# Performance work log

Measured on AMD Instinct MI355X. Metric: run time of the kernel, lower is better.

The kernel has to match this reference:

```python
import math
import jax, jax.numpy as jnp
from jax import lax

D_MODEL = 2048
BATCH = 4
SEQ = 2048
DEPTH = 4
DEC_BATCH = 128
DEC_SEQ = 8

N_AB = (DEPTH + 1) // 2
N_C = DEPTH // 2
HEAD = 64
W_A = D_MODEL // 2
H_A = W_A // HEAD
LORA_W = 64
LORA_A = 64
LORA_G = 160
COLS_A = 3 * W_A + LORA_W + LORA_A + LORA_G
W_B = D_MODEL // 2
N_BLK_B = W_B // HEAD
CONV_W = 4
LRU_C = 8.0
COLS_AB = COLS_A + 2 * W_B
W_C = D_MODEL
GRP_C = 16
N_GRP_C = W_C // GRP_C
P_C = 64
D_FF = 5632
D_PLE = 256
RMS_EPS = 1e-6
GN_EPS = 64e-5


def rmsnorm(x, g):
    xf = x.astype(jnp.float32)
    y = xf * lax.rsqrt(jnp.mean(xf * xf, axis=-1, keepdims=True) + RMS_EPS)
    return (y * g.astype(jnp.float32)).astype(x.dtype)


def swiglu(h, wg, wu, wd):
    return (jax.nn.silu(h @ wg) * (h @ wu)) @ wd


def _linear_combine(e1, e2):
    a1, b1 = e1
    a2, b2 = e2
    return (a1 * a2, a2 * b1 + b2)


def _complex_linear_combine(e1, e2):
    a1r, a1i, b1r, b1i = e1
    a2r, a2i, b2r, b2i = e2
    return (a2r * a1r - a2i * a1i, a2r * a1i + a2i * a1r,
            a2r * b1r - a2i * b1i + b2r, a2r * b1i + a2i * b1r + b2i)


def rwkv7_mix(za, shift_prev, wkv0, mu, w0, w2, a0, a2, g2, k_k, k_a, r_k, lnx_g, lnx_b):
    f32 = jnp.float32
    bsz, t = za.shape[0], za.shape[1]
    za = za.astype(f32)
    zprev = jnp.concatenate([shift_prev[:, None, :].astype(f32), za[:, :-1]], axis=1)
    zs = za + (zprev - za) * mu.astype(f32)
    r, k, v, xw, xa, xg = jnp.split(
        zs, [W_A, 2 * W_A, 3 * W_A, 3 * W_A + LORA_W, 3 * W_A + LORA_W + LORA_A], axis=-1)
    w_log = -jax.nn.softplus(-(w0 + jnp.tanh(xw) @ w2)) - 0.5
    decay = jnp.exp(-jnp.exp(w_log))
    a = jax.nn.sigmoid(a0 + xa @ a2)
    g = jax.nn.sigmoid(xg) @ g2
    kk = k * k_k
    k = k * (1.0 + (a - 1.0) * k_a)
    heads = lambda u: u.reshape(bsz, t, H_A, HEAD)
    kk = heads(kk)
    kk = kk / jnp.maximum(jnp.sqrt(jnp.sum(kk * kk, axis=-1, keepdims=True)), 1e-12)
    r, k, v, decay, a = heads(r), heads(k), heads(v), heads(decay), heads(a)

    def step(S, inp):
        r_t, w_t, k_t, v_t, kk_t, a_t = inp
        sa = jnp.einsum('bhij,bhj->bhi', S, -kk_t)
        S = (S * w_t[:, :, None, :] + sa[..., None] * (kk_t * a_t)[:, :, None, :]
             + v_t[..., None] * k_t[:, :, None, :])
        return S, jnp.einsum('bhij,bhj->bhi', S, r_t)

    tmaj = lambda u: jnp.swapaxes(u, 0, 1)
    s_last, y = lax.scan(step, wkv0.astype(f32), tuple(tmaj(u) for u in (r, decay, k, v, kk, a)))
    y = tmaj(y)
    mu_y = jnp.mean(y, axis=-1, keepdims=True)
    var = jnp.mean(jnp.square(y - mu_y), axis=-1, keepdims=True)
    yn = ((y - mu_y) * lax.rsqrt(var + GN_EPS)).reshape(bsz, t, W_A) * lnx_g + lnx_b
    bonus = (jnp.sum(r * k * r_k, axis=-1, keepdims=True) * v).reshape(bsz, t, W_A)
    return (yn + bonus) * g, s_last, za[:, -1]


def rglru_mix(xb, gb, h0, conv_buf, conv_w, conv_b, wa, ba, wx, bx, lam):
    f32 = jnp.float32
    bsz, t = xb.shape[0], xb.shape[1]
    xpad = jnp.concatenate([conv_buf.astype(f32), xb.astype(f32)], axis=1)
    xc = conv_b.astype(f32)
    for j in range(CONV_W):
        xc = xc + xpad[:, j:j + t] * conv_w[j]
    blk = xc.reshape(bsz, t, N_BLK_B, HEAD)
    gate_r = jax.nn.sigmoid(jnp.einsum('btnh,nhk->btnk', blk, wa).reshape(bsz, t, W_B) + ba)
    gate_i = jax.nn.sigmoid(jnp.einsum('btnh,nhk->btnk', blk, wx).reshape(bsz, t, W_B) + bx)
    log_a = -LRU_C * gate_r * jax.nn.softplus(-lam)
    a = jnp.exp(log_a)
    b = jnp.sqrt(-jnp.expm1(2.0 * log_a)) * (gate_i * xc)
    b = b.at[:, 0].add(a[:, 0] * h0.astype(f32))
    _, h = lax.associative_scan(_linear_combine, (a, b), axis=1)
    y = h * jax.nn.gelu(gb.astype(f32))
    return y, h[:, -1], xpad[:, xpad.shape[1] - (CONV_W - 1):]


def s5_mix(u, h0_re, h0_im, a_re, a_im, log_dt, b_re, b_im, c_re, c_im, d_skip, w_glu, b_glu):
    f32 = jnp.float32
    bsz, t = u.shape[0], u.shape[1]
    uf = u.astype(f32)
    ug = uf.reshape(bsz, t, N_GRP_C, GRP_C)
    a_re = a_re.astype(f32)
    a_im = a_im.astype(f32)
    dt = jnp.exp(log_dt.astype(f32))[:, None]
    mag = jnp.exp(dt * a_re)
    ab_re, ab_im = mag * jnp.cos(dt * a_im), mag * jnp.sin(dt * a_im)
    den = a_re * a_re + a_im * a_im
    f_re = ((ab_re - 1.0) * a_re + ab_im * a_im) / den
    f_im = (ab_im * a_re - (ab_re - 1.0) * a_im) / den
    bb_re = f_re[..., None] * b_re - f_im[..., None] * b_im
    bb_im = f_re[..., None] * b_im + f_im[..., None] * b_re
    bu_re = jnp.einsum('btgc,gpc->btgp', ug, bb_re)
    bu_im = jnp.einsum('btgc,gpc->btgp', ug, bb_im)
    h0_re = h0_re.astype(f32)
    h0_im = h0_im.astype(f32)
    bu_re = bu_re.at[:, 0].add(ab_re * h0_re - ab_im * h0_im)
    bu_im = bu_im.at[:, 0].add(ab_re * h0_im + ab_im * h0_re)
    shp = (1, t, N_GRP_C, P_C)
    _, _, h_re, h_im = lax.associative_scan(
        _complex_linear_combine,
        (jnp.broadcast_to(ab_re, shp), jnp.broadcast_to(ab_im, shp), bu_re, bu_im), axis=1)
    y = (jnp.einsum('btgp,gcp->btgc', h_re, c_re)
         - jnp.einsum('btgp,gcp->btgc', h_im, c_im)).reshape(bsz, t, W_C) + d_skip * uf
    z = jax.nn.gelu(y)
    return z * jax.nn.sigmoid(z @ w_glu + b_glu), h_re[:, -1], h_im[:, -1]


def trunk(x, p, st_wkv, st_shift, st_h, st_conv, st_cre, st_cim, w):
    new_wkv, new_shift, new_h, new_conv, new_cre, new_cim = [], [], [], [], [], []
    for l in range(DEPTH):
        j = l // 2
        x = x + 0.5 * swiglu(rmsnorm(x, w['norm_ffn1'][l]), w['ffn1_wg'][l], w['ffn1_wu'][l], w['ffn1_wd'][l])
        hmix = rmsnorm(x, w['norm_mix'][l])
        if l % 2 == 0:
            z = hmix @ w['w_in_ab'][j]
            za, zbx, zbg = jnp.split(z, [COLS_A, COLS_A + W_B], axis=-1)
            ya, s_wkv, s_shift = rwkv7_mix(
                za, st_shift[j], st_wkv[j], w['mu_a'][j], w['w0_a'][j], w['w2_a'][j], w['a0_a'][j],
                w['a2_a'][j], w['g2_a'][j], w['kk_a'][j], w['ka_a'][j], w['rk_a'][j],
                w['lnx_g'][j], w['lnx_b'][j])
            yb, s_h, s_conv = rglru_mix(
                zbx, zbg, st_h[j], st_conv[j], w['conv_w_b'][j], w['conv_b_b'][j], w['wa_b'][j],
                w['ba_b'][j], w['wx_b'][j], w['bx_b'][j], w['lam_b'][j])
            x = x + jnp.concatenate([ya, yb], axis=-1).astype(x.dtype) @ w['w_out_ab'][j]
            new_wkv.append(s_wkv)
            new_shift.append(s_shift)
            new_h.append(s_h)
            new_conv.append(s_conv)
        else:
            yc, s_re, s_im = s5_mix(
                hmix, st_cre[j], st_cim[j], w['a_re_c'][j], w['a_im_c'][j], w['log_dt_c'][j],
                w['b_re_c'][j], w['b_im_c'][j], w['c_re_c'][j], w['c_im_c'][j], w['d_c'][j],
                w['w_glu_c'][j], w['b_glu_c'][j])
            x = x + yc.astype(x.dtype)
            new_cre.append(s_re)
            new_cim.append(s_im)
        x = x + 0.5 * swiglu(rmsnorm(x, w['norm_ffn2'][l]), w['ffn2_wg'][l], w['ffn2_wu'][l], w['ffn2_wd'][l])
        gate = jax.nn.sigmoid(rmsnorm(x, w['norm_ple'][l]) @ w['ple_gate'][l])
        x = x + gate * (p[l] @ w['ple_proj'][l])
    y = rmsnorm(x, w['final_norm'])
    stk = lambda lst, ref: jnp.stack(lst).astype(ref.dtype)
    return y, (stk(new_wkv, st_wkv), stk(new_shift, st_shift), stk(new_h, st_h),
               stk(new_conv, st_conv), stk(new_cre, st_cre), stk(new_cim, st_cim))


def setup_inputs(seed: int = 0) -> dict:
    key = jax.random.key(seed)
    keys = jax.random.split(key, 96)
    counter = [0]
    f32 = jnp.float32

    def nk():
        k = keys[counter[0]]
        counter[0] += 1
        return k

    nrm = lambda shape, scale: jax.random.normal(nk(), shape, f32) * scale
    gain = lambda shape: 1.0 + 0.01 * jax.random.normal(nk(), shape, f32)
    unif = lambda shape, lo, hi: jax.random.uniform(nk(), shape, f32, lo, hi)

    d = {}
    d['x_prompt'] = nrm((BATCH, SEQ, D_MODEL), 1.0)
    d['x_sample'] = nrm((DEC_BATCH, DEC_SEQ, D_MODEL), 1.0)
    d['state_a_wkv'] = nrm((N_AB, DEC_BATCH, H_A, HEAD, HEAD), 0.5)
    d['state_a_shift'] = nrm((N_AB, DEC_BATCH, COLS_A), 1.0)
    d['state_b_h'] = nrm((N_AB, DEC_BATCH, W_B), 0.5)
    d['state_b_conv'] = nrm((N_AB, DEC_BATCH, CONV_W - 1, W_B), 1.0)
    d['state_c_re'] = nrm((N_C, DEC_BATCH, N_GRP_C, P_C), 0.1)
    d['state_c_im'] = nrm((N_C, DEC_BATCH, N_GRP_C, P_C), 0.1)
    d['p_prompt'] = nrm((DEPTH, BATCH, SEQ, D_PLE), 1.0)
    d['p_sample'] = nrm((DEPTH, DEC_BATCH, DEC_SEQ, D_PLE), 1.0)
    d['norm_ffn1'] = gain((DEPTH, D_MODEL))
    d['ffn1_wg'] = nrm((DEPTH, D_MODEL, D_FF), D_MODEL ** -0.5)
    d['ffn1_wu'] = nrm((DEPTH, D_MODEL, D_FF), D_MODEL ** -0.5)
    d['ffn1_wd'] = nrm((DEPTH, D_FF, D_MODEL), D_FF ** -0.5)
    d['norm_mix'] = gain((DEPTH, D_MODEL))
    d['norm_ffn2'] = gain((DEPTH, D_MODEL))
    d['ffn2_wg'] = nrm((DEPTH, D_MODEL, D_FF), D_MODEL ** -0.5)
    d['ffn2_wu'] = nrm((DEPTH, D_MODEL, D_FF), D_MODEL ** -0.5)
    d['ffn2_wd'] = nrm((DEPTH, D_FF, D_MODEL), D_FF ** -0.5)
    d['norm_ple'] = gain((DEPTH, D_MODEL))
    d['ple_gate'] = nrm((DEPTH, D_MODEL, D_MODEL), D_MODEL ** -0.5)
    d['ple_proj'] = nrm((DEPTH, D_PLE, D_MODEL), D_PLE ** -0.5)
    d['w_in_ab'] = nrm((N_AB, D_MODEL, COLS_AB), D_MODEL ** -0.5)
    d['mu_a'] = unif((N_AB, COLS_A), 0.0, 1.0)
# ... rest of the reference not shown
```

## Files before the change

kernel.hip:

```cpp
#include <hip/hip_runtime.h>
#include <cstdio>
#include <cstdint>
namespace pg8 {
#define PG8_LAS __attribute__((address_space(3)))
typedef unsigned short bf16_t;
typedef short bf16x8 __attribute__((ext_vector_type(8)));
typedef float f32x4 __attribute__((ext_vector_type(4)));
typedef unsigned u32x4 __attribute__((ext_vector_type(4)));
constexpr int BM = 256, BK = 64, HALF = 128, HTB = HALF * BK * 2  , STAGE_BYTES = 8 * HTB, NXCD = 8, WGM = 8;

__host__ __device__ __forceinline__ int lds_byte(int r, int c) { const int st = (r >> 4) * 2 + (c >> 5), rr = r & 15, cc = c & 31, ob = rr * 64 + cc * 2; return st * 1024 + (ob ^ (((ob >> 9) & 1) << 5)); }
__host__ __device__ __forceinline__ void stage_rc(int b, int& R, int& C) { const int st = b / 1024, sb = b % 1024, swz = sb ^ (((sb >> 9) & 1) << 5); R = (st >> 1) * 16 + swz / 64; C = (st & 1) * 32 + (swz % 64) / 2; }
__host__ __device__ __forceinline__ int perm32(int rho) { const int n = rho >> 4, i = rho & 15; return 8 * (i >> 2) + 4 * n + (i & 3); }

struct Unit { int pm, pn; };
struct Gemm { const bf16_t* A; const bf16_t* Bt; int M, N, K; };

struct StaticOrder {
    int nM, nN, nwg, G, c;
    __host__ __device__ void init(int M, int N, int G_, int c_) { nM = M / BM; nN = N / BM; nwg = nM * nN; G = G_; c = c_; }
    __host__ __device__ bool next(int i, Unit& u) const {
        const long L = (long)i * G + c; if (L >= nwg) return false;
        int wgid = (int)L; { const int q = nwg / NXCD, r = nwg % NXCD, xcd = wgid % NXCD, off = wgid / NXCD; wgid = (xcd < r ? xcd * (q + 1) : r * (q + 1) + (xcd - r) * q) + off; }
        const int nig = WGM * nN, gid = wgid / nig, fm = gid * WGM, gsz = (nM - fm) < WGM ? (nM - fm) : WGM;
// ... 265 lines not shown
DI float softplus_acc(float x) { return x > 20.f ? x : log1pf(expf(x)); }
#define XB_TMO      128
#define XB_XCNT(j)  (256  + 64 * (j))
#define XB_XSUB(j)  (1280 + 64 * (j))
#define XB_XGEN(j)  (2304 + 64 * (j))
#define XB_TOP      3328
#define XB_TOPGEN   3392
#define XCD_BAR_WORDS 3456
#define XB_SPIN_CAP (1u << 18)

__device__ __forceinline__ unsigned xb_ld(unsigned* p)              { return __hip_atomic_load(p, __ATOMIC_RELAXED, __HIP_MEMORY_SCOPE_AGENT); }
__device__ __forceinline__ unsigned xb_add(unsigned* p, unsigned v) { return __hip_atomic_fetch_add(p, v, __ATOMIC_RELAXED, __HIP_MEMORY_SCOPE_AGENT); }
__device__ __forceinline__ unsigned xb_xcc_id() { return (unsigned)__builtin_amdgcn_s_getreg((3 << 11) | 20) & 0xFu; }
#define XB_SPIN(cond, bar) do { unsigned _sp = 0; while (cond) { __builtin_amdgcn_s_sleep(1); \
    if ((++_sp & 255u) == 0u) { if (xb_ld(&(bar)[XB_TMO])) break; if (_sp > XB_SPIN_CAP) { atomicAdd(&(bar)[XB_TMO], 1u); break; } } } } while (0)

struct XcdBarrier {
    unsigned* bar; unsigned x;
    volatile LAS unsigned* st;
};

__device__ __forceinline__ XcdBarrier xcd_barrier_post(unsigned* bar, volatile LAS unsigned* st) {
    XcdBarrier b; b.bar = bar; b.x = xb_xcc_id(); b.st = st;
    if (threadIdx.x == 0) (void)xb_add(&bar[XB_XCNT(b.x)], 1u);
    return b;
}
__device__ __forceinline__ void xcd_barrier_complete(unsigned* bar, unsigned x, unsigned& nloc, unsigned& nx) {
    const unsigned G = gridDim.x * gridDim.y * gridDim.z;
    unsigned sum, cnt, mine, sp = 0u;
    for (;;) {
        sum = 0u; cnt = 0u; mine = 0u;
#pragma unroll
        for (unsigned j = 0; j < 16; ++j) { const unsigned c = xb_ld(&bar[XB_XCNT(j)]); sum += c; cnt += (c > 0u) ? 1u : 0u; mine = (j == x) ? c : mine; }
        if (sum == G) break;
        __builtin_amdgcn_s_sleep(1);
        if ((++sp & 255u) == 0u) { if (xb_ld(&bar[XB_TMO])) break; if (sp > XB_SPIN_CAP) { atomicAdd(&bar[XB_TMO], 1u); break; } }
    }
    nloc = mine > 0u ? mine : 1u; nx = cnt > 0u ? cnt : 1u;
}

__device__ __forceinline__ void xcd_barrier(const XcdBarrier& b) {
    asm volatile("s_waitcnt vmcnt(0)" ::: "memory");
    __syncthreads();
    if (threadIdx.x == 0) {
        unsigned* bar = b.bar;
        __builtin_amdgcn_s_waitcnt(0);
        unsigned nloc = b.st[0], nx = b.st[1];
        if (nloc == 0u) { xcd_barrier_complete(bar, b.x, nloc, nx); b.st[0] = nloc; b.st[1] = nx; }
        const unsigned old = xb_add(&bar[XB_XSUB(b.x)], 1u);
        const unsigned gen = old / nloc;
        if (old + 1u == (gen + 1u) * nloc) {
            __builtin_amdgcn_fence(__ATOMIC_RELEASE, "agent");
            asm volatile("s_waitcnt vmcnt(0)" ::: "memory");
            const unsigned og = xb_add(&bar[XB_TOP], 1u);
            const unsigned tg = og / nx;
            if (og + 1u == (tg + 1u) * nx) xb_add(&bar[XB_TOPGEN], 1u);
            else XB_SPIN(xb_ld(&bar[XB_TOPGEN]) == tg, bar);
            __builtin_amdgcn_fence(__ATOMIC_ACQUIRE, "agent");
            xb_add(&bar[XB_XGEN(b.x)], 1u);
            asm volatile("s_waitcnt vmcnt(0)" ::: "memory");
        } else {
            XB_SPIN(xb_ld(&bar[XB_XGEN(b.x)]) == gen, bar);
            __builtin_amdgcn_fence(__ATOMIC_ACQUIRE, "agent");
            asm volatile("s_waitcnt vmcnt(0)" ::: "memory");
        }
    }
    __syncthreads();
}
struct Args { const float* in[53]; float* out; unsigned char* ws; };
struct KArgsT { const GAS float* in_[53]; GAS float* out_; GAS unsigned char* ws_; };
typedef const __attribute__((address_space(4))) KArgsT* KA;
#define INP(k) ((const float*)a->in_[k])
#define OUTP ((float*)a->out_)
#define WSP ((unsigned char*)a->ws_)
#define FRESH(p) asm volatile("" : "+s"(p))
struct Frame {
    LAS unsigned char* lds;
    volatile LAS unsigned* MISC;
    gu32* ctl;
    int tid, lane, wave, vcu, G, gw, NGW;
};
DI void refresh(Frame& F) { int t = threadIdx.x; asm volatile("" : "+v"(t)); F.tid = t; F.lane = t & 63; F.wave = __builtin_amdgcn_readfirstlane(t >> 6); F.gw = F.vcu * NWAVES + F.wave; }

DI void tr_item(const float* W, int ldw, int k0, int n0, bf16* WT, int dstK, int drow0, const float* ksc, LAS float* scr, int lane) {
#pragma unroll 8
    for (int i = 0; i < 32; ++i) { const int kk = 2 * i + (lane >> 5); float v = W[(size_t)(k0 + kk) * ldw + n0 + (lane & 31)]; if (ksc) v *= ksc[k0 + kk]; scr[kk * 33 + (lane & 31)] = v; }
    LDS_WAIT(); asm volatile("" ::: "memory");
    const int c = lane & 7;
#pragma unroll
    for (int j = 0; j < 4; ++j) { const int n = (lane >> 3) + 8 * j; const LAS float* s = scr + (8 * c) * 33 + n;
        v4u o; o.x = pk2(s[0 * 33], s[1 * 33]); o.y = pk2(s[2 * 33], s[3 * 33]); o.z = pk2(s[4 * 33], s[5 * 33]); o.w = pk2(s[6 * 33], s[7 * 33]);
        *(v4u*)(WT + (size_t)(drow0 + n) * dstK + k0 + 8 * c) = o; }
    LDS_WAIT(); asm volatile("" ::: "memory");
}
DI void s5_coef(KA a, int j, int g, int p, float& abr, float& abi, float& fr, float& fi) {
    const int ix = (j * 128 + g) * 64 + p; const float are = INP(42)[ix], aim = INP(43)[ix], dt = expf(INP(44)[j * 128 + g]);
    const float mag = expf(dt * are); abr = mag * cosf(dt * aim); abi = mag * sinf(dt * aim);
    const float den = are * are + aim * aim; fr = ((abr - 1.0f) * are + abi * aim) / den; fi = (abi * are - (abr - 1.0f) * aim) / den;
}
DI void p0_prologue(KA a, Frame& F) {
    unsigned char* ws = WSP;
    LAS float* scr = (LAS float*)(F.lds + RING_OFF + F.wave * 16384);
    constexpr int NA = 16 * 5632, NB = 8 * 5632, NC = 8 * 2048, ND = 2 * 5408, NE = 4 * 256, NIT = NA + NB + NC + ND + NE;
    for (int it = F.gw; it < NIT; it += F.NGW) {
        int r = it; const float* W; const float* ksc = nullptr; bf16* dst; int ldw, k0, n0, dstK, drow0;
        if (r < NA) { const int mtx = r / 5632, rr = r % 5632, lf = mtx >> 1, gu = mtx & 1, l = lf >> 1, f = lf & 1, kb = rr / 176, nb = rr % 176;
            const float* src = f ? (gu ? INP(17) : INP(16)) : (gu ? INP(12) : INP(11));
            W = src + (size_t)l * D * FF; ldw = FF; k0 = kb * 64; n0 = nb * 32; dst = (bf16*)(ws + WS_WGU + (size_t)lf * SZ_WGU); dstK = D; drow0 = (n0 >> 7) * 256 + (n0 & 127) + gu * 128 - n0;
            ksc = (f ? INP(15) : INP(10)) + l * D; }
        else if ((r -= NA) < NB) { const int mtx = r / 5632, rr = r % 5632, l = mtx >> 1, f = mtx & 1, kb = rr / 64, nb = rr % 64;
            W = (f ? INP(18) : INP(13)) + (size_t)l * FF * D; ldw = D; k0 = kb * 64; n0 = nb * 32; dst = (bf16*)(ws + WS_WD + (size_t)mtx * SZ_WD); dstK = FF; drow0 = 0; }
        else if ((r -= NB) < NC) { const int mtx = r / 2048, rr = r % 2048, kb = rr / 64, nb = rr % 64;
            if (mtx < 4) { W = INP(20) + (size_t)mtx * D * D; dst = (bf16*)(ws + WS_PLEG + (size_t)mtx * SZ_SQ); ksc = INP(19) + mtx * D; }
            else if (mtx < 6) { W = INP(41) + (size_t)(mtx - 4) * D * D; dst = (bf16*)(ws + WS_WOUT + (size_t)(mtx - 4) * SZ_SQ); }
            else { W = INP(50) + (size_t)(mtx - 6) * D * D; dst = (bf16*)(ws + WS_WGLU + (size_t)(mtx - 6) * SZ_SQ); }
            ldw = D; k0 = kb * 64; n0 = nb * 32; dstK = D; drow0 = 0; }
        else if ((r -= NC) < ND) { const int j = r / 5408, rr = r % 5408, kb = rr / 169, nb = rr % 169;
            W = INP(22) + (size_t)j * D * 5408; ldw = 5408; k0 = kb * 64; n0 = nb * 32; dst = (bf16*)(ws + WS_WIN + (size_t)j * SZ_WIN); dstK = D; drow0 = 0; ksc = INP(14) + (2 * j) * D; }
        else { r -= ND; const int l = r / 256, rr = r % 256, kb = rr / 64, nb = rr % 64;
            W = INP(21) + (size_t)l * 256 * D; ldw = D; k0 = kb * 64; n0 = nb * 32; dst = (bf16*)(ws + WS_PLEP + (size_t)l * SZ_PLEP); dstK = 256; drow0 = 0; }
        tr_item(W, ldw, k0, n0, dst, dstK, n0 + drow0, ksc, scr, F.lane);
    }
    const int gt = F.gw * 64 + F.lane, NGT = F.NGW * 64;
    for (int i = gt; i < 2 * 224 * 256; i += NGT) { const int j = i / (224 * 256), r = i % (224 * 256); *(v4u*)(ws + WS_WIN + (size_t)j * SZ_WIN + ((size_t)5408 * D + (size_t)r * 8) * 2) = (v4u){0u, 0u, 0u, 0u}; }
    for (int i = gt; i < 2 * 3072 * 48; i += NGT) { const int j = i / (3072 * 48), r = i % (3072 * 48), n = r / 48, kv = (r % 48) * 8; float v[8];
#pragma unroll
        for (int e = 0; e < 8; ++e) { const int k = kv + e; float x = 0.f;
            if (n < 1024) { if (k < 64) x = INP(25)[((size_t)j * 64 + k) * 1024 + n]; }
            else if (n < 2048) { if (k >= 64 && k < 128) x = INP(27)[((size_t)j * 64 + (k - 64)) * 1024 + (n - 1024)]; }
            else { if (k >= 128 && k < 288) x = INP(28)[((size_t)j * 160 + (k - 128)) * 1024 + (n - 2048)]; }
            v[e] = x; }
        *(v4u*)(ws + WS_WLORA + (size_t)j * SZ_WLORA + ((size_t)n * 384 + kv) * 2) = (v4u){pk2(v[0], v[1]), pk2(v[2], v[3]), pk2(v[4], v[5]), pk2(v[6], v[7])}; }
    for (int i = gt; i < 2 * 2048 * 128; i += NGT) { const int j = i / (2048 * 128), r = i % (2048 * 128), n = r / 128, kv = (r % 128) * 8; const int blk = (n & 1023) >> 6, ko = n & 63; float v[8];
        const float* src = (n < 1024 ? INP(36) : INP(38)) + ((size_t)j * 16 + blk) * 4096;
#pragma unroll
        for (int e = 0; e < 8; ++e) { const int k = kv + e; v[e] = ((k >> 6) == blk) ? src[(k & 63) * 64 + ko] : 0.f; }
        *(v4u*)(ws + WS_WGATE + (size_t)j * SZ_WGATE + ((size_t)n * 1024 + kv) * 2) = (v4u){pk2(v[0], v[1]), pk2(v[2], v[3]), pk2(v[4], v[5]), pk2(v[6], v[7])}; }
    for (int i = gt; i < 2 * 128 * 64; i += NGT) { const int j = i / 8192, g = (i % 8192) / 64, p = i % 64; float abr, abi, fr, fi; s5_coef(a, j, g, p, abr, abi, fr, fi);
        *(f32x2*)(ws + WS_S5AB + (size_t)i * 8) = (f32x2){abr, abi}; }
    for (int i = gt; i < 2 * 128 * 8 * 64; i += NGT) { const int j = i / 65536, g = (i / 512) % 128, nb = (i / 64) % 8, ln = i % 64, n = nb * 16 + (ln & 15), p = n >> 1, part = n & 1, quad = ln >> 4; float v[8];
        float abr, abi, fr, fi; s5_coef(a, j, g, p, abr, abi, fr, fi);
#pragma unroll
        for (int e = 0; e < 8; ++e) { const int k = quad * 8 + e; float x = 0.f;
            if (k < 16) { const size_t ix = (((size_t)j * 128 + g) * 64 + p) * 16 + k; const float br = INP(45)[ix], bi = INP(46)[ix]; const float bb = part ? (fr * bi + fi * br) : (fr * br - fi * bi); x = bb * INP(14)[(2 * j + 1) * D + g * 16 + k]; }
            v[e] = x; }
        *(v4u*)(ws + WS_S5BUB + (size_t)i * 16) = (v4u){pk2(v[0], v[1]), pk2(v[2], v[3]), pk2(v[4], v[5]), pk2(v[6], v[7])}; }
    for (int i = gt; i < 2 * 128 * 4 * 64; i += NGT) { const int j = i / 32768, g = (i / 256) % 128, ks = (i / 64) % 4, ln = i % 64, c = ln & 15, quad = ln >> 4; float v[8];
#pragma unroll
        for (int e = 0; e < 8; ++e) { const int k = ks * 32 + quad * 8 + e, p = k >> 1, part = k & 1; const size_t ix = (((size_t)j * 128 + g) * 16 + c) * 64 + p; v[e] = part ? -INP(48)[ix] : INP(47)[ix]; }
        *(v4u*)(ws + WS_S5CB + (size_t)i * 16) = (v4u){pk2(v[0], v[1]), pk2(v[2], v[3]), pk2(v[4], v[5]), pk2(v[6], v[7])}; }
    for (int i = gt; i < 2 * 2048; i += NGT) { const int j = i / 2048, c = i % 2048; ((float*)(ws + WS_S5DG))[i] = INP(49)[i] * INP(14)[(2 * j + 1) * D + c]; }
    for (int i = gt; i < 4 * M * 32; i += NGT) { const int l = i / (M * 32), r = i % (M * 32), m = r / 32, kv = (r % 32) * 8;
        const float* src = (m < MPR) ? INP(8) + ((size_t)l * MPR + m) * 256 + kv : INP(9) + ((size_t)l * 1024 + (m - MPR)) * 256 + kv;
        const f32x4 x0 = *(const f32x4*)src, x1 = *(const f32x4*)(src + 4);
        *(v4u*)(ws + WS_PB + (size_t)i * 16) = (v4u){pk2(x0[0], x0[1]), pk2(x0[2], x0[3]), pk2(x1[0], x1[1]), pk2(x1[2], x1[3])}; }
    float* X = (float*)(ws + WS_X); bf16* XB = (bf16*)(ws + WS_XB); float* ssq = (float*)(ws + WS_SSQ);
    for (int m = F.gw; m < M; m += F.NGW) { const float* src = (m < MPR) ? INP(0) + (size_t)m * D : INP(1) + (size_t)(m - MPR) * D; float s = 0.f;
#pragma unroll
        for (int i = 0; i < 8; ++i) { const int c = F.lane * 4 + 256 * i; const f32x4 v = *(const f32x4*)(src + c); *(f32x4*)(X + (size_t)m * D + c) = v; *(v2u*)(XB + (size_t)m * D + c) = (v2u){pk2(v[0], v[1]), pk2(v[2], v[3])};
            s += (v[0] * v[0] + v[1] * v[1]) + (v[2] * v[2] + v[3] * v[3]); }
        s = wave_sum(s); if (F.lane == 0) ssq[m] = s; }
}
constexpr size_t RW_PROMPT = (size_t)64 * 2048 * 384;
DI size_t rw_off(bool smp, int b, int h, int t) { return smp ? RW_PROMPT + ((size_t)(b * 16 + h) * 8 + t) * 384 : ((size_t)(b * 16 + h) * 2048 + t) * 384; }
DI void mix_pass_a(KA a, Frame& F, int j) {
    unsigned char* ar = WSP + WS_AR; const float* Z = (const float*)(ar + AR_Z); bf16* A2 = (bf16*)(ar + AR_A2); bf16* XCB = (bf16*)(ar + AR_XCB);
    const float* mu = INP(23) + j * COLSA; const float* cw = INP(34) + j * 4096; const float* cb = INP(35) + j * 1024; const int lane = F.lane;
    for (int m = F.gw; m < M; m += F.NGW) {
        const bool smp = m >= MPR; const int b = smp ? (m - MPR) >> 3 : m >> 11, t = smp ? (m - MPR) & 7 : m & 2047, T = smp ? TS : TP;
        const float* zr = Z + (size_t)m * ZP; const float* zp = t > 0 ? zr - ZP : (smp ? INP(3) + ((size_t)j * NBS + b) * COLSA : nullptr);
#pragma unroll
        for (int i = 0; i < 6; ++i) { const int c = lane + 64 * i; float v = 0.f;
            if (c < 288) { const int cc = 3072 + c; const float z = zr[cc], p = zp ? zp[cc] : 0.f, zs = z + (p - z) * mu[cc]; v = c < 64 ? tanhf(zs) : (c < 128 ? zs : sigmoid_acc(zs)); }
            A2[(size_t)m * 384 + c] = (bf16)f2bf(v); }
#pragma unroll
        for (int i = 0; i < 4; ++i) { const int ch = lane * 4 + 256 * i; f32x4 acc = *(const f32x4*)(cb + ch);
#pragma unroll
            for (int jj = 0; jj < 4; ++jj) { const int s = t - 3 + jj; f32x4 xin = (f32x4){0.f, 0.f, 0.f, 0.f};
                if (s >= 0) xin = *(const f32x4*)(zr + (ptrdiff_t)(s - t) * ZP + COLSA + ch);
                else if (smp) xin = *(const f32x4*)(INP(5) + (((size_t)j * NBS + b) * 3 + (3 + s)) * 1024 + ch);
                acc += xin * *(const f32x4*)(cw + jj * 1024 + ch); }
            *(v2u*)(XCB + (size_t)m * 1024 + ch) = (v2u){pk2(acc[0], acc[1]), pk2(acc[2], acc[3])}; }
        if (t == T - 1) { float* dst = OUTP + (smp ? O_S_SHIFT + ((size_t)j * NBS + b) * COLSA : O_P_SHIFT + ((size_t)j * NBP + b) * COLSA);
            for (int c = lane * 4; c < COLSA; c += 256) *(f32x4*)(dst + c) = *(const f32x4*)(zr + c); }
        if (t >= T - 3) { const int r = t - (T - 3); float* dst = OUTP + (smp ? O_S_CONV + (((size_t)j * NBS + b) * 3 + r) * 1024 : O_P_CONV + (((size_t)j * NBP + b) * 3 + r) * 1024);
#pragma unroll
            for (int i = 0; i < 4; ++i) { const int ch = lane * 4 + 256 * i; *(f32x4*)(dst + ch) = *(const f32x4*)(zr + COLSA + ch); } }
    }
}
DI void mix_pass_b(KA a, Frame& F, int j) {
    unsigned char* ar = WSP + WS_AR; const float* Z = (const float*)(ar + AR_Z); const bf16* XCB = (const bf16*)(ar + AR_XCB); float* L = (float*)(ar + AR_L); float* GT = (float*)(ar + AR_GT);
    float* RW = (float*)(ar + AR_RW); float* BON = (float*)(ar + AR_BON);
    const float* mu = INP(23) + j * COLSA; const float* w0 = INP(24) + j * 1024; const float* a0 = INP(26) + j * 1024; const float* kka = INP(29) + j * 1024; const float* kaa = INP(30) + j * 1024; const float* rk = INP(31) + j * 1024;
    const float* ba = INP(37) + j * 1024; const float* bx = INP(39) + j * 1024; const float* lam = INP(40) + j * 1024; const int lane = F.lane;
    for (int m = F.gw; m < M; m += F.NGW) {
        const bool smp = m >= MPR; const int b = smp ? (m - MPR) >> 3 : m >> 11, t = smp ? (m - MPR) & 7 : m & 2047;
        const float* zr = Z + (size_t)m * ZP; const float* zp = t > 0 ? zr - ZP : (smp ? INP(3) + ((size_t)j * NBS + b) * COLSA : nullptr);
        float* Lr = L + (size_t)m * 3072;
        for (int h = 0; h < 16; ++h) { const int c = h * 64 + lane;
            const float zr_ = zr[c], zk_ = zr[1024 + c], zv_ = zr[2048 + c];
            const float pr = zp ? zp[c] : 0.f, pk = zp ? zp[1024 + c] : 0.f, pv = zp ? zp[2048 + c] : 0.f;
            const float r = zr_ + (pr - zr_) * mu[c], k = zk_ + (pk - zk_) * mu[1024 + c], v = zv_ + (pv - zv_) * mu[2048 + c];
            const float wl = -softplus_acc(-(w0[c] + Lr[c])) - 0.5f, w = expf(-expf(wl));
            const float aa = sigmoid_acc(a0[c] + Lr[1024 + c]);
            float kk = k * kka[c]; const float n2 = wave_sum(kk * kk); kk = kk / fmaxf(sqrtf(n2), 1e-12f);
            const float kp = k * (1.0f + (aa - 1.0f) * kaa[c]);
            const float bon = wave_sum(r * kp * rk[c]);
            float* p = RW + rw_off(smp, b, h, t);
            p[lane] = r; p[64 + lane] = w; p[128 + lane] = kp; p[192 + lane] = kk; p[256 + lane] = kk * aa; p[320 + lane] = v;
            if (lane == 0) BON[(size_t)m * 16 + h] = bon; }
#pragma unroll
        for (int i = 0; i < 4; ++i) { const int ch = lane * 4 + 256 * i; float* gp = GT + (size_t)m * 2048 + ch;
            const f32x4 gr = *(const f32x4*)gp, gi = *(const f32x4*)(gp + 1024), zg = *(const f32x4*)(zr + 4384 + ch); const v2u xw = *(const v2u*)(XCB + (size_t)m * 1024 + ch);
            const float xc[4] = {bf_lo(xw[0]), bf_hi(xw[0]), bf_lo(xw[1]), bf_hi(xw[1])}; f32x4 av, bv, gb;
#pragma unroll
            for (int e = 0; e < 4; ++e) { const float g_r = sigmoid_acc(gr[e] + ba[ch + e]), g_i = sigmoid_acc(gi[e] + bx[ch + e]); const float la = -8.0f * g_r * softplus_acc(-lam[ch + e]);
                av[e] = expf(la); bv[e] = sqrtf(-expm1f(2.0f * la)) * (g_i * xc[e]); gb[e] = gelu_tanh(zg[e]); }
            *(f32x4*)gp = av; *(f32x4*)(gp + 1024) = bv; *(f32x4*)(Lr + ch) = gb; }
    }
}
DI void mix_pass_c(KA a, Frame& F, int j) {
    unsigned char* ar = WSP + WS_AR; const float* Y = (const float*)(ar + AR_Y); bf16* YMIX = (bf16*)(ar + AR_YMIX); const float* L = (const float*)(ar + AR_L); const float* RW = (const float*)(ar + AR_RW); const float* BON = (const float*)(ar + AR_BON);
    const float* lg = INP(32) + j * 1024; const float* lb = INP(33) + j * 1024; const int lane = F.lane;
    for (int m = F.gw; m < M; m += F.NGW) {
        const bool smp = m >= MPR; const int b = smp ? (m - MPR) >> 3 : m >> 11, t = smp ? (m - MPR) & 7 : m & 2047;
        for (int h = 0; h < 16; ++h) { const int c = h * 64 + lane; const float y = Y[(size_t)m * 1024 + c];
            const float mean = wave_sum(y) * (1.0f / 64.0f), d = y - mean, var = wave_sum(d * d) * (1.0f / 64.0f);
            const float yn = d * (1.0f / sqrtf(var + GN_EPS)) * lg[c] + lb[c];
            const float v = RW[rw_off(smp, b, h, t) + 320 + lane], g = L[(size_t)m * 3072 + 2048 + c];
            YMIX[(size_t)m * 2048 + c] = (bf16)f2bf((yn + BON[(size_t)m * 16 + h] * v) * g); }
    }
}
DI void rwkv_job(Frame& F, const float* rw, int T, const float* s_in, float* s_out, float* Yp, int half) {
    LAS float* lds = (LAS float*)F.lds; LAS float* ybuf = lds + 2 * 6144;
    const int tid = F.tid, lane = F.lane, q = lane & 15, rl = F.wave * 4 + (lane >> 4), i = half * 32 + rl;
    f32x4 S = s_in ? *(const f32x4*)(s_in + i * 64 + 4 * q) : (f32x4){0.f, 0.f, 0.f, 0.f};
    const int nch = (T + 15) >> 4; f32x4 pre[3];
    { const int ns = T < 16 ? T : 16;
#pragma unroll
      for (int k = 0; k < 3; ++k) { const int idx = (tid + 512 * k) * 4; if (idx < ns * 384) *(LAS f32x4*)(lds + idx) = *(const f32x4*)(rw + idx); } }
    __syncthreads();
    for (int c = 0; c < nch; ++c) {
        const int cur = c & 1, ns = (T - 16 * c) < 16 ? (T - 16 * c) : 16; const bool more = (c + 1 < nch); const int nsn = more ? ((T - 16 * (c + 1)) < 16 ? (T - 16 * (c + 1)) : 16) : 0;
        if (more) { const float* src = rw + (size_t)(c + 1) * 6144;
#pragma unroll
            for (int k = 0; k < 3; ++k) { const int idx = (tid + 512 * k) * 4; pre[k] = (idx < nsn * 384) ? *(const f32x4*)(src + idx) : (f32x4){0.f, 0.f, 0.f, 0.f}; } }
        LAS float* buf = lds + cur * 6144;
        for (int tt = 0; tt < ns; ++tt) { LAS float* bs = buf + tt * 384;
            const f32x4 r4 = *(LAS f32x4*)(bs + 4 * q), w4 = *(LAS f32x4*)(bs + 64 + 4 * q), k4 = *(LAS f32x4*)(bs + 128 + 4 * q), kk4 = *(LAS f32x4*)(bs + 192 + 4 * q), b4 = *(LAS f32x4*)(bs + 256 + 4 * q); const float v = bs[320 + i];
            float sa = -((S[0] * kk4[0] + S[1] * kk4[1]) + (S[2] * kk4[2] + S[3] * kk4[3])); sa = sum16(sa);
            S = S * w4 + sa * b4 + v * k4;
            float y = (S[0] * r4[0] + S[1] * r4[1]) + (S[2] * r4[2] + S[3] * r4[3]); y = sum16(y);
            if (q == 0) ybuf[tt * 32 + rl] = y; }
        __syncthreads();
        { const int tt = tid >> 5, rr = tid & 31; if (tt < ns) Yp[(size_t)(16 * c + tt) * 1024 + half * 32 + rr] = ybuf[tid]; }
        if (more) { LAS float* nb = lds + (cur ^ 1) * 6144;
#pragma unroll
            for (int k = 0; k < 3; ++k) { const int idx = (tid + 512 * k) * 4; if (idx < nsn * 384) *(LAS f32x4*)(nb + idx) = pre[k]; } }
        __syncthreads();
    }
    *(f32x4*)(s_out + i * 64 + 4 * q) = S;
}
DI void scan_phase(KA a, Frame& F, int j) {
    unsigned char* ar = WSP + WS_AR; const float* RW = (const float*)(ar + AR_RW); float* Y = (float*)(ar + AR_Y); bf16* YMIX = (bf16*)(ar + AR_YMIX); const float* GT = (const float*)(ar + AR_GT); const float* L = (const float*)(ar + AR_L);
    const int nA = F.G / 2;
    if (F.vcu < nA) {
        for (int pj = F.vcu; pj < 128; pj += nA) { const int half = pj & 1, bh = pj >> 1, b = bh >> 4, h = bh & 15;
            rwkv_job(F, RW + (size_t)bh * 2048 * 384, TP, nullptr, OUTP + O_P_WKV + (((size_t)j * NBP + b) * 16 + h) * 4096, Y + (size_t)(b * TP) * 1024 + h * 64, half); }
    } else {
        const int w2 = F.vcu - nA, n2 = F.G - nA; LAS float* sA = (LAS float*)F.lds; LAS float* sB = sA + 512;
        for (int lj = w2; lj < 128; lj += n2) { const int b = lj >> 5, ch = (lj & 31) * 32 + (F.tid & 31), seg = F.tid >> 5; const size_t m0 = (size_t)b * TP + seg * 128;
            float A = 1.f, Bv = 0.f;
#pragma unroll 8
            for (int t = 0; t < 128; ++t) { const float a_ = GT[(m0 + t) * 2048 + ch], b_ = GT[(m0 + t) * 2048 + 1024 + ch]; Bv = a_ * Bv + b_; A *= a_; }
            sA[F.tid] = A; sB[F.tid] = Bv; __syncthreads();
            float hh = 0.f; for (int s = 0; s < seg; ++s) hh = sA[s * 32 + (F.tid & 31)] * hh + sB[s * 32 + (F.tid & 31)];
#pragma unroll 8
            for (int t = 0; t < 128; ++t) { const float a_ = GT[(m0 + t) * 2048 + ch], b_ = GT[(m0 + t) * 2048 + 1024 + ch]; hh = a_ * hh + b_; YMIX[(m0 + t) * 2048 + 1024 + ch] = (bf16)f2bf(hh * L[(m0 + t) * 3072 + ch]); }
            if (seg == 15) OUTP[O_P_H + ((size_t)j * NBP + b) * 1024 + ch] = hh;
            __syncthreads(); }
        for (int sj = w2; sj < 256; sj += n2) { const int idx = sj * 512 + F.tid, b = idx >> 10, ch = idx & 1023; float hh = INP(4)[((size_t)j * NBS + b) * 1024 + ch];
#pragma unroll
            for (int t = 0; t < 8; ++t) { const size_t m = MPR + b * 8 + t; hh = GT[m * 2048 + ch] * hh + GT[m * 2048 + 1024 + ch]; YMIX[m * 2048 + 1024 + ch] = (bf16)f2bf(hh * L[m * 3072 + ch]); }
            OUTP[O_S_H + ((size_t)j * NBS + b) * 1024 + ch] = hh; }
        for (int sj = w2; sj < 4096; sj += n2) { const int half = sj & 1, bh = sj >> 1, b = bh >> 4, h = bh & 15; const size_t so = (((size_t)j * NBS + b) * 16 + h) * 4096;
            rwkv_job(F, RW + RW_PROMPT + (size_t)bh * 8 * 384, TS, INP(2) + so, OUTP + O_S_WKV + so, Y + (size_t)(MPR + b * 8) * 1024 + h * 64, half); }
    }
}
template <bool SMP> DI void s5_job(KA a, Frame& F, int j, int g, size_t m0, int nchunks, int b0, const bf16* XB, const float* ssq) {
    unsigned char* ws = WSP; const int lane = F.lane, t16 = lane & 15, quad = lane >> 4;
    LAS float* BUc = (LAS float*)(F.lds + F.wave * 12800); LAS unsigned* Hc = (LAS unsigned*)(F.lds + F.wave * 12800 + 8448);
    bf16* ZG = (bf16*)(ws + WS_AR + AR_ZG);
    bf16x8 bub[8], cb[4];
#pragma unroll
    for (int nb = 0; nb < 8; ++nb) bub[nb] = *(const bf16x8*)(ws + WS_S5BUB + ((((size_t)j * 128 + g) * 8 + nb) * 64 + lane) * 16);
#pragma unroll
    for (int ks = 0; ks < 4; ++ks) cb[ks] = *(const bf16x8*)(ws + WS_S5CB + ((((size_t)j * 128 + g) * 4 + ks) * 64 + lane) * 16);
    const f32x2 ab = *(const f32x2*)(ws + WS_S5AB + (((size_t)j * 128 + g) * 64 + lane) * 8); const float ar_ = ab[0], ai_ = ab[1];
    const float dg = ((const float*)(ws + WS_S5DG))[j * 2048 + g * 16 + t16];
    float hr = 0.f, hi = 0.f;
    for (int c = 0; c < nchunks; ++c) { const size_t mc = m0 + (size_t)c * 16;
        bf16x8 af = (bf16x8){0, 0, 0, 0, 0, 0, 0, 0}; if (quad < 2) af = *(const bf16x8*)(XB + (mc + t16) * 2048 + g * 16 + quad * 8);
        float rs[4];
#pragma unroll
        for (int jj = 0; jj < 4; ++jj) rs[jj] = __builtin_amdgcn_rsqf(ssq[mc + quad * 4 + jj] * (1.0f / 2048.0f) + 1e-6f);
#pragma unroll
        for (int nb = 0; nb < 8; ++nb) { const f32x4 d = __builtin_amdgcn_mfma_f32_16x16x32_bf16(af, bub[nb], (f32x4){0.f, 0.f, 0.f, 0.f}, 0, 0, 0);
#pragma unroll
            for (int jj = 0; jj < 4; ++jj) BUc[(quad * 4 + jj) * 132 + nb * 16 + t16] = d[jj] * rs[jj]; }
        LDS_WAIT(); asm volatile("" ::: "memory");
#pragma unroll
        for (int tt = 0; tt < 16; ++tt) {
            if (SMP && (tt & 7) == 0) { const size_t si = (((size_t)j * NBS + (b0 + 2 * c + (tt >> 3))) * 128 + g) * 64 + lane; hr = INP(6)[si]; hi = INP(7)[si]; }
            const f32x2 bu = *(LAS f32x2*)(BUc + tt * 132 + 2 * lane);
            const float nr = ar_ * hr - ai_ * hi + bu[0], ni = ar_ * hi + ai_ * hr + bu[1]; hr = nr; hi = ni;
            Hc[tt * 68 + lane] = pg8::cvt_pk_bf16(hr, hi);
            if (SMP && (tt & 7) == 7) { const size_t si = (((size_t)j * NBS + (b0 + 2 * c + (tt >> 3))) * 128 + g) * 64 + lane; OUTP[O_S_CRE + si] = hr; OUTP[O_S_CIM + si] = hi; }
        }
        LDS_WAIT(); asm volatile("" ::: "memory");
        f32x4 acc = (f32x4){0.f, 0.f, 0.f, 0.f};
#pragma unroll
        for (int ks = 0; ks < 4; ++ks) { const bf16x8 ah = *(LAS bf16x8*)((LAS unsigned char*)Hc + t16 * 272 + ks * 64 + quad * 16); acc = __builtin_amdgcn_mfma_f32_16x16x32_bf16(ah, cb[ks], acc, 0, 0, 0); }
#pragma unroll
        for (int jj = 0; jj < 4; ++jj) { const size_t o = (mc + quad * 4 + jj) * 2048 + g * 16 + t16; const float xb = __uint_as_float((unsigned)XB[o] << 16);
            ZG[o] = (bf16)f2bf(gelu_tanh(acc[jj] + dg * rs[jj] * xb)); }
        LDS_WAIT(); asm volatile("" ::: "memory");
    }
    if (!SMP) { const int b = (int)(m0 >> 11); const size_t si = (((size_t)j * NBP + b) * 128 + g) * 64 + lane; OUTP[O_P_CRE + si] = hr; OUTP[O_P_CIM + si] = hi; }
}
DI void s5_phase(KA a, Frame& F, int j, const bf16* XB, const float* ssq) {
    if (F.wave < 2) { for (int jp = F.vcu * 2 + F.wave; jp < 512; jp += F.G * 2) { const int b = jp >> 7, g = jp & 127; s5_job<false>(a, F, j, g, (size_t)b * TP, 128, 0, XB, ssq); } }
    else { for (int js = F.vcu * 6 + (F.wave - 2); js < 1024; js += F.G * 6) { const int g = js >> 3, s = js & 7; s5_job<true>(a, F, j, g, (size_t)MPR + (size_t)s * 128, 8, 16 * s, XB, ssq); } }
}
DI void final_phase(KA a, Frame& F, const float* ssq) {
    const float* X = (const float*)(WSP + WS_X); const float* fn = INP(52);
    for (int m = F.gw; m < M; m += F.NGW) { const float rs = 1.0f / sqrtf(ssq[m] * (1.0f / 2048.0f) + 1e-6f);
#pragma unroll
        for (int i = 0; i < 8; ++i) { const int c = F.lane * 4 + 256 * i; *(f32x4*)(OUTP + (size_t)m * D + c) = *(const f32x4*)(X + (size_t)m * D + c) * rs * *(const f32x4*)(fn + c); } }
}
#define GEMM_SITE(EPI, AEXPR, BEXPR, NN, KK, ...) do { FRESH(a); unsigned char* ws = WSP; unsigned char* ar = ws + WS_AR; float* X = (float*)(ws + WS_X); float* SSQ = (float*)(ws + WS_SSQ); (void)ar; (void)X; (void)SSQ; \
        bf16* XBc = (bf16*)(ws + WS_XB + (size_t)xcur * ((size_t)M * D * 2)); bf16* XBn = (bf16*)(ws + WS_XB + (size_t)(xcur ^ 1) * ((size_t)M * D * 2)); (void)XBc; (void)XBn; \
        pg8::Gemm g_{(const bf16*)(AEXPR), (const bf16*)(BEXPR), M, NN, KK}; pg8::StaticOrder S_; S_.init(M, NN, F.G, (int)blockIdx.x); \
        EPI E_{__VA_ARGS__}; pg8::gemm_phase<EPI, pg8::StaticOrder, true, true>(F.lds + RING_OFF, g_, S_, E_); } while (0)
__global__ void __launch_bounds__(NWAVES * 64, 2) trunk_fwd(Args args_by_value) {
    extern __shared__ __attribute__((aligned(16))) unsigned char lds[];
    KA a = (KA)__builtin_amdgcn_kernarg_segment_ptr();
    Frame F;
    F.lds = (LAS unsigned char*)lds; F.MISC = (volatile LAS unsigned*)(F.lds + MISC_OFF);
    F.tid = threadIdx.x; F.lane = F.tid & 63; F.wave = __builtin_amdgcn_readfirstlane(F.tid >> 6);
    F.G = gridDim.x; { const int bx = blockIdx.x; F.vcu = (F.G % 8 == 0) ? (bx % 8) * (F.G / 8) + bx / 8 : bx; }
    F.gw = F.vcu * NWAVES + F.wave; F.NGW = F.G * NWAVES;
    for (int u = F.tid; u < (LDS_BYTES - LDSCTL_OFF) / 4; u += NWAVES * 64) ((LAS unsigned*)(F.lds + LDSCTL_OFF))[u] = 0u;
    __syncthreads();
    (void)xcd_barrier_post((unsigned*)(WSP + WS_CTL) + CW_BAR, F.MISC + 8);
#define GRID_BAR() do { FRESH(a); XcdBarrier b_; b_.bar = (unsigned*)(WSP + WS_CTL) + CW_BAR; b_.x = xb_xcc_id(); b_.st = F.MISC + 8; xcd_barrier(b_); } while (0)

    FRESH(a); refresh(F); p0_prologue(a, F); GRID_BAR();

    int xcur = 0;
    for (int hl = 0; hl < 8; ++hl) {
        const int l = hl >> 1, f = hl & 1, lf = hl;
        GEMM_SITE(pg8::EpiSwiGLU, XBc, ws + WS_WGU + (size_t)lf * SZ_WGU, NGU, D, (bf16*)(ar + AR_HID), FF, SSQ + (size_t)(4 * l + 2 * f) * M);
        GRID_BAR();
        GEMM_SITE(pg8::EpiRes<0>, ar + AR_HID, ws + WS_WD + (size_t)lf * SZ_WD, D, FF, X, XBc, SSQ + (size_t)(4 * l + 2 * f + 1) * M, 0.5f, nullptr, nullptr, nullptr, nullptr);
        GRID_BAR();
        if (f == 0) {
            const int j = l >> 1;
            if ((l & 1) == 0) {
                GEMM_SITE(pg8::EpiF32, XBc, ws + WS_WIN + (size_t)j * SZ_WIN, ZP, D, (float*)(ar + AR_Z), ZP, SSQ + (size_t)(4 * l + 1) * M);
                GRID_BAR();
                FRESH(a); refresh(F); mix_pass_a(a, F, j);
                GRID_BAR();
                GEMM_SITE(pg8::EpiF32, ar + AR_A2, ws + WS_WLORA + (size_t)j * SZ_WLORA, 3072, 384, (float*)(ar + AR_L), 3072, nullptr);
                GEMM_SITE(pg8::EpiF32, ar + AR_XCB, ws + WS_WGATE + (size_t)j * SZ_WGATE, 2048, 1024, (float*)(ar + AR_GT), 2048, nullptr);
                GRID_BAR();
                FRESH(a); refresh(F); mix_pass_b(a, F, j);
                GRID_BAR();
                FRESH(a); refresh(F); scan_phase(a, F, j);
                GRID_BAR();
                FRESH(a); refresh(F); mix_pass_c(a, F, j);
                GRID_BAR();
                GEMM_SITE(pg8::EpiRes<0>, ar + AR_YMIX, ws + WS_WOUT + (size_t)j * SZ_SQ, D, D, X, XBc, SSQ + (size_t)(4 * l + 2) * M, 1.0f, nullptr, nullptr, nullptr, nullptr);
                GRID_BAR();
            } else {
                FRESH(a); refresh(F); s5_phase(a, F, j, (const bf16*)(WSP + WS_XB + (size_t)xcur * ((size_t)M * D * 2)), (const float*)(WSP + WS_SSQ) + (size_t)(4 * l + 1) * M);
                GRID_BAR();
                GEMM_SITE(pg8::EpiRes<2>, ar + AR_ZG, ws + WS_WGLU + (size_t)j * SZ_SQ, D, D, X, XBc, SSQ + (size_t)(4 * l + 2) * M, 1.0f, nullptr, nullptr, (const bf16*)(ar + AR_ZG), INP(51) + j * 2048);
                GRID_BAR();
            }
        } else {
            GEMM_SITE(pg8::EpiF32, ws + WS_PB + (size_t)l * M * 256 * 2, ws + WS_PLEP + (size_t)l * SZ_PLEP, D, 256, (float*)(ar + AR_PPT), D, nullptr);
            GEMM_SITE(pg8::EpiRes<1>, XBc, ws + WS_PLEG + (size_t)l * SZ_SQ, D, D, X, XBn, SSQ + (size_t)(4 * l + 4) * M, 1.0f, SSQ + (size_t)(4 * l + 3) * M, (const float*)(ar + AR_PPT), nullptr, nullptr);
            GRID_BAR();
            xcur ^= 1;
        }
    }
    FRESH(a); refresh(F); final_phase(a, F, (const float*)(WSP + WS_SSQ) + (size_t)16 * M);
}

extern "C" void kernel_launch(void* const* d_in, const int* in_sizes, int n_in, void* d_out, int out_size, void* d_ws, size_t ws_size, hipStream_t stream) {
    static int grid = 0;
    if (grid == 0) {
        if (n_in != 53 || out_size != (int)O_END || ws_size < WS_END) { fprintf(stderr, "kernel_launch: unexpected problem (n_in %d, out %d, ws %zu, need %zu)\n", n_in, out_size, ws_size, (size_t)WS_END); grid = -1; return; }
        int dev = 0, cus = 0, per_cu = 0;
        if (hipGetDevice(&dev) != hipSuccess || hipDeviceGetAttribute(&cus, hipDeviceAttributeMultiprocessorCount, dev) != hipSuccess) { grid = -1; return; }
        if (hipFuncSetAttribute((const void*)trunk_fwd, hipFuncAttributeMaxDynamicSharedMemorySize, LDS_BYTES) != hipSuccess) { fprintf(stderr, "kernel_launch: hipFuncSetAttribute failed\n"); grid = -1; return; }
        if (hipOccupancyMaxActiveBlocksPerMultiprocessor(&per_cu, (const void*)trunk_fwd, NWAVES * 64, LDS_BYTES) != hipSuccess || per_cu < 1) { fprintf(stderr, "kernel_launch: occupancy query says %d blocks per CU\n", per_cu); (void)hipGetLastError(); grid = -1; return; }
        grid = cus;
    }
    if (grid < 0) return;
// ... 7 lines not shown
```

Before: 10.51 ms.

## Vectorize weight transpose, prefetch RWKV step operands and S5 chunk loads

The prologue weight transpose now loads f32x4 vectors directly into registers and writes packed bf16 rows, replacing the LDS scratch round trip and its waits. The RWKV-7 recurrence loop software-pipelines its LDS reads for the next timestep and reorders the state update so the independent part is computed before the cross-lane reduction. The S5 scan loop prefetches the next chunk's activations, sum-of-squares and residual values one iteration ahead. This trades more live registers for less exposed memory latency on serial paths.

Result: faster. 9.858 ms (-6.2%).

```diff
diff --git a/kernel.hip b/kernel.hip
--- a/kernel.hip
+++ b/kernel.hip
@@ -371,16 +371,16 @@
 };
 DI void refresh(Frame& F) { int t = threadIdx.x; asm volatile("" : "+v"(t)); F.tid = t; F.lane = t & 63; F.wave = __builtin_amdgcn_readfirstlane(t >> 6); F.gw = F.vcu * NWAVES + F.wave; }
 
-DI void tr_item(const float* W, int ldw, int k0, int n0, bf16* WT, int dstK, int drow0, const float* ksc, LAS float* scr, int lane) {
-#pragma unroll 8
-    for (int i = 0; i < 32; ++i) { const int kk = 2 * i + (lane >> 5); float v = W[(size_t)(k0 + kk) * ldw + n0 + (lane & 31)]; if (ksc) v *= ksc[k0 + kk]; scr[kk * 33 + (lane & 31)] = v; }
-    LDS_WAIT(); asm volatile("" ::: "memory");
-    const int c = lane & 7;
-#pragma unroll
-    for (int j = 0; j < 4; ++j) { const int n = (lane >> 3) + 8 * j; const LAS float* s = scr + (8 * c) * 33 + n;
-        v4u o; o.x = pk2(s[0 * 33], s[1 * 33]); o.y = pk2(s[2 * 33], s[3 * 33]); o.z = pk2(s[4 * 33], s[5 * 33]); o.w = pk2(s[6 * 33], s[7 * 33]);
-        *(v4u*)(WT + (size_t)(drow0 + n) * dstK + k0 + 8 * c) = o; }
-    LDS_WAIT(); asm volatile("" ::: "memory");
+DI void tr_item(const float* W, int ldw, int k0, int n0, bf16* WT, int dstK, int drow0, const float* ksc, int lane) {
+    const int c = lane >> 3, q = lane & 7; const float* src = W + (size_t)(k0 + 8 * c) * ldw + n0 + 4 * q; f32x4 v[8];
+#pragma unroll
+    for (int i = 0; i < 8; ++i) v[i] = *(const f32x4*)(src + (size_t)i * ldw);
+    if (ksc) { const f32x4 s0 = *(const f32x4*)(ksc + k0 + 8 * c), s1 = *(const f32x4*)(ksc + k0 + 8 * c + 4);
+#pragma unroll
+        for (int i = 0; i < 4; ++i) { v[i] = v[i] * s0[i]; v[4 + i] = v[4 + i] * s1[i]; } }
+    bf16* d = WT + (size_t)(drow0 + 4 * q) * dstK + k0 + 8 * c;
+#pragma unroll
+    for (int e = 0; e < 4; ++e) *(v4u*)(d + (size_t)e * dstK) = (v4u){pk2(v[0][e], v[1][e]), pk2(v[2][e], v[3][e]), pk2(v[4][e], v[5][e]), pk2(v[6][e], v[7][e])};
 }
 DI void s5_coef(KA a, int j, int g, int p, float& abr, float& abi, float& fr, float& fi) {
     const int ix = (j * 128 + g) * 64 + p; const float are = INP(42)[ix], aim = INP(43)[ix], dt = expf(INP(44)[j * 128 + g]);
@@ -389,7 +389,6 @@
 }
 DI void p0_prologue(KA a, Frame& F) {
     unsigned char* ws = WSP;
-    LAS float* scr = (LAS float*)(F.lds + RING_OFF + F.wave * 16384);
     constexpr int NA = 16 * 5632, NB = 8 * 5632, NC = 8 * 2048, ND = 2 * 5408, NE = 4 * 256, NIT = NA + NB + NC + ND + NE;
     for (int it = F.gw; it < NIT; it += F.NGW) {
         int r = it; const float* W; const float* ksc = nullptr; bf16* dst; int ldw, k0, n0, dstK, drow0;
@@ -408,7 +407,7 @@
             W = INP(22) + (size_t)j * D * 5408; ldw = 5408; k0 = kb * 64; n0 = nb * 32; dst = (bf16*)(ws + WS_WIN + (size_t)j * SZ_WIN); dstK = D; drow0 = 0; ksc = INP(14) + (2 * j) * D; }
         else { r -= ND; const int l = r / 256, rr = r % 256, kb = rr / 64, nb = rr % 64;
             W = INP(21) + (size_t)l * 256 * D; ldw = D; k0 = kb * 64; n0 = nb * 32; dst = (bf16*)(ws + WS_PLEP + (size_t)l * SZ_PLEP); dstK = 256; drow0 = 0; }
-        tr_item(W, ldw, k0, n0, dst, dstK, n0 + drow0, ksc, scr, F.lane);
+        tr_item(W, ldw, k0, n0, dst, dstK, n0 + drow0, ksc, F.lane);
     }
     const int gt = F.gw * 64 + F.lane, NGT = F.NGW * 64;
     for (int i = gt; i < 2 * 224 * 256; i += NGT) { const int j = i / (224 * 256), r = i % (224 * 256); *(v4u*)(ws + WS_WIN + (size_t)j * SZ_WIN + ((size_t)5408 * D + (size_t)r * 8) * 2) = (v4u){0u, 0u, 0u, 0u}; }
@@ -535,12 +534,16 @@
 #pragma unroll
             for (int k = 0; k < 3; ++k) { const int idx = (tid + 512 * k) * 4; pre[k] = (idx < nsn * 384) ? *(const f32x4*)(src + idx) : (f32x4){0.f, 0.f, 0.f, 0.f}; } }
         LAS float* buf = lds + cur * 6144;
-        for (int tt = 0; tt < ns; ++tt) { LAS float* bs = buf + tt * 384;
-            const f32x4 r4 = *(LAS f32x4*)(bs + 4 * q), w4 = *(LAS f32x4*)(bs + 64 + 4 * q), k4 = *(LAS f32x4*)(bs + 128 + 4 * q), kk4 = *(LAS f32x4*)(bs + 192 + 4 * q), b4 = *(LAS f32x4*)(bs + 256 + 4 * q); const float v = bs[320 + i];
-            float sa = -((S[0] * kk4[0] + S[1] * kk4[1]) + (S[2] * kk4[2] + S[3] * kk4[3])); sa = sum16(sa);
-            S = S * w4 + sa * b4 + v * k4;
+        f32x4 r4 = *(LAS f32x4*)(buf + 4 * q), w4 = *(LAS f32x4*)(buf + 64 + 4 * q), k4 = *(LAS f32x4*)(buf + 128 + 4 * q), kk4 = *(LAS f32x4*)(buf + 192 + 4 * q), b4 = *(LAS f32x4*)(buf + 256 + 4 * q); float v = buf[320 + i];
+        for (int tt = 0; tt < ns; ++tt) { const int tn = (tt + 1 < ns) ? tt + 1 : tt; LAS float* bs = buf + tn * 384;
+            const f32x4 r4n = *(LAS f32x4*)(bs + 4 * q), w4n = *(LAS f32x4*)(bs + 64 + 4 * q), k4n = *(LAS f32x4*)(bs + 128 + 4 * q), kk4n = *(LAS f32x4*)(bs + 192 + 4 * q), b4n = *(LAS f32x4*)(bs + 256 + 4 * q); const float vn = bs[320 + i];
+            float sa = -((S[0] * kk4[0] + S[1] * kk4[1]) + (S[2] * kk4[2] + S[3] * kk4[3]));
+            const f32x4 pre = S * w4 + v * k4;
+            sa = sum16(sa);
+            S = pre + sa * b4;
             float y = (S[0] * r4[0] + S[1] * r4[1]) + (S[2] * r4[2] + S[3] * r4[3]); y = sum16(y);
-            if (q == 0) ybuf[tt * 32 + rl] = y; }
+            if (q == 0) ybuf[tt * 32 + rl] = y;
+            r4 = r4n; w4 = w4n; k4 = k4n; kk4 = kk4n; b4 = b4n; v = vn; }
         __syncthreads();
         { const int tt = tid >> 5, rr = tid & 31; if (tt < ns) Yp[(size_t)(16 * c + tt) * 1024 + half * 32 + rr] = ybuf[tid]; }
         if (more) { LAS float* nb = lds + (cur ^ 1) * 6144;
@@ -588,11 +591,15 @@
     const f32x2 ab = *(const f32x2*)(ws + WS_S5AB + (((size_t)j * 128 + g) * 64 + lane) * 8); const float ar_ = ab[0], ai_ = ab[1];
     const float dg = ((const float*)(ws + WS_S5DG))[j * 2048 + g * 16 + t16];
     float hr = 0.f, hi = 0.f;
+    bf16x8 afn; float ssn[4]; bf16 xbn[4];
+#define S5_LOAD(mc_) do { afn = (bf16x8){0, 0, 0, 0, 0, 0, 0, 0}; if (quad < 2) afn = *(const bf16x8*)(XB + ((mc_) + t16) * 2048 + g * 16 + quad * 8); \
+        _Pragma("unroll") for (int jj = 0; jj < 4; ++jj) { ssn[jj] = ssq[(mc_) + quad * 4 + jj]; xbn[jj] = XB[((mc_) + quad * 4 + jj) * 2048 + g * 16 + t16]; } } while (0)
+    S5_LOAD(m0);
     for (int c = 0; c < nchunks; ++c) { const size_t mc = m0 + (size_t)c * 16;
-        bf16x8 af = (bf16x8){0, 0, 0, 0, 0, 0, 0, 0}; if (quad < 2) af = *(const bf16x8*)(XB + (mc + t16) * 2048 + g * 16 + quad * 8);
-        float rs[4];
-#pragma unroll
-        for (int jj = 0; jj < 4; ++jj) rs[jj] = __builtin_amdgcn_rsqf(ssq[mc + quad * 4 + jj] * (1.0f / 2048.0f) + 1e-6f);
+        const bf16x8 af = afn; float rs[4], xbv[4];
+#pragma unroll
+        for (int jj = 0; jj < 4; ++jj) { rs[jj] = __builtin_amdgcn_rsqf(ssn[jj] * (1.0f / 2048.0f) + 1e-6f); xbv[jj] = __uint_as_float((unsigned)xbn[jj] << 16); }
+        if (c + 1 < nchunks) S5_LOAD(mc + 16);
 #pragma unroll
         for (int nb = 0; nb < 8; ++nb) { const f32x4 d = __builtin_amdgcn_mfma_f32_16x16x32_bf16(af, bub[nb], (f32x4){0.f, 0.f, 0.f, 0.f}, 0, 0, 0);
 #pragma unroll
@@ -611,10 +618,11 @@
 #pragma unroll
         for (int ks = 0; ks < 4; ++ks) { const bf16x8 ah = *(LAS bf16x8*)((LAS unsigned char*)Hc + t16 * 272 + ks * 64 + quad * 16); acc = __builtin_amdgcn_mfma_f32_16x16x32_bf16(ah, cb[ks], acc, 0, 0, 0); }
 #pragma unroll
-        for (int jj = 0; jj < 4; ++jj) { const size_t o = (mc + quad * 4 + jj) * 2048 + g * 16 + t16; const float xb = __uint_as_float((unsigned)XB[o] << 16);
-            ZG[o] = (bf16)f2bf(gelu_tanh(acc[jj] + dg * rs[jj] * xb)); }
+        for (int jj = 0; jj < 4; ++jj) { const size_t o = (mc + quad * 4 + jj) * 2048 + g * 16 + t16;
+            ZG[o] = (bf16)f2bf(gelu_tanh(acc[jj] + dg * rs[jj] * xbv[jj])); }
         LDS_WAIT(); asm volatile("" ::: "memory");
     }
+#undef S5_LOAD
     if (!SMP) { const int b = (int)(m0 >> 11); const size_t si = (((size_t)j * NBP + b) * 128 + g) * 64 + lane; OUTP[O_P_CRE + si] = hr; OUTP[O_P_CIM + si] = hi; }
 }
 DI void s5_phase(KA a, Frame& F, int j, const bf16* XB, const float* ssq) {
```
